# Optimization experiments

Hardware: AMD Instinct MI355X
Metric: run time of the kernel (lower is better)

The kernel has to match this reference:

```python
import math
import jax
import jax.numpy as jnp
from jax import lax
import numpy as np

D_MODEL = 1024
BATCH = 2
SEQ = 8192
DEC_BATCH = 32
DEC_SEQ = 1
PAST_LEN = 8192
PAGE_SIZE = 128

N_MEM = 256
NSA_HEADS = 8
NSA_KV_HEADS = 2
NSA_GROUP = NSA_HEADS // NSA_KV_HEADS
HEAD_DIM = 64
CMP_BLOCK = 32
CMP_STRIDE = 16
SEL_BLOCK = 64
SEL_TOP = 16
WINDOW = 512
Q_BLOCK = 128
N_KV_SLOTS = 4
FORCE_BONUS = 1e4
GLA_HEADS = 4
GLA_DK = 64
GLA_DV = 128
GLA_GATE_RANK = 16
GLA_GATE_TAU = 16.0
GLA_CHUNK = 64
X_HEADS = 4
X_HEAD_DIM = 128
N_BUCKETS = 32
MAX_DISTANCE = 128
D_FF = 2816
CONV_W = 3
N_BRANCH = 3
EPS = 1e-6
NEG_INF = -1e30
TINY = 1e-30

NSA_QW = NSA_HEADS * HEAD_DIM
NSA_KVW = 6 * NSA_KV_HEADS * HEAD_DIM
NSA_GW = 3 * NSA_HEADS
GLA_KW = GLA_HEADS * GLA_DK
GLA_VW = GLA_HEADS * GLA_DV
X_W = X_HEADS * X_HEAD_DIM
IN_SIZES = (NSA_QW, NSA_KVW, NSA_GW, GLA_KW, GLA_KW, GLA_VW, GLA_GATE_RANK, GLA_VW, X_W, N_BRANCH * D_MODEL)
D_IN = sum(IN_SIZES)


def _rmsnorm(x, g):
    xf = x.astype(jnp.float32)
    y = xf * lax.rsqrt(jnp.mean(xf * xf, axis=-1, keepdims=True) + EPS)
    return (y * g.astype(jnp.float32)).astype(x.dtype)


def _t5_bucket(rel):
    n = jnp.maximum(rel, 0)
    max_exact = N_BUCKETS // 2
    nf = jnp.maximum(n, 1).astype(jnp.float32)
    large = max_exact + (jnp.log(nf / max_exact) / math.log(MAX_DISTANCE / max_exact)
                         * (N_BUCKETS - max_exact)).astype(jnp.int32)
    return jnp.where(n < max_exact, n, jnp.minimum(large, N_BUCKETS - 1))


def _masked_softmax(s, mask, axis):
    s = jnp.where(mask, s, NEG_INF)
    m = jnp.max(s, axis=axis, keepdims=True)
    p = jnp.where(mask, jnp.exp(s - m), 0.0)
    return p / jnp.maximum(jnp.sum(p, axis=axis, keepdims=True), TINY)


def _compress(rows, pe, w1, w2):
    b, length, nkv, dh = rows.shape
    n_chunks = length // CMP_STRIDE
    n_cmp = (length - CMP_BLOCK) // CMP_STRIDE + 1
    chunks = rows[:, :n_chunks * CMP_STRIDE].reshape(b, n_chunks, CMP_STRIDE, nkv, dh)
    hid = None
    for r in range(CMP_BLOCK // CMP_STRIDE):
        sl = slice(r * CMP_STRIDE, (r + 1) * CMP_STRIDE)
        part = jnp.einsum('bcjkd,jde->bcke', chunks + pe[sl][None, None, :, None, :], w1[sl])[:, r:r + n_cmp]
        hid = part if hid is None else hid + part
    return jax.nn.gelu(hid) @ w2


def _cmp_sel_overlap(n_cmp, n_sel):
    cs = (jnp.arange(n_cmp) * CMP_STRIDE)[:, None]
    ss = (jnp.arange(n_sel) * SEL_BLOCK)[None, :]
    return ((cs < ss + SEL_BLOCK) & (cs + CMP_BLOCK > ss)).astype(jnp.float32)


def _nsa_attend(q, gates, k_cmp, v_cmp, k_sel, v_sel, k_win, v_win, q0, pw0, rel_bias):
    b, tq = q.shape[:2]
    length = k_sel.shape[1]
    lw = k_win.shape[1]
    n_cmp = k_cmp.shape[1]
    n_sel = -(-length // SEL_BLOCK)
    top = min(SEL_TOP, n_sel)
    qb = min(Q_BLOCK, tq)
    nqb = -(-tq // qb)
    tp = nqb * qb
    f32 = jnp.float32
    scale = HEAD_DIM ** -0.5

    def blocks(a):
        a = jnp.pad(a, [(0, 0), (0, tp - tq)] + [(0, 0)] * (a.ndim - 2))
        return jnp.moveaxis(a.reshape((b, nqb, qb) + a.shape[2:]), 1, 0)

    q_blk = blocks(q.reshape(b, tq, NSA_KV_HEADS, NSA_GROUP, HEAD_DIM))
    g_blk = blocks(gates.reshape(b, tq, NSA_KV_HEADS, NSA_GROUP, 3))
    pad_sel = n_sel * SEL_BLOCK - length
    ks_blk = jnp.pad(k_sel, ((0, 0), (0, pad_sel), (0, 0), (0, 0))).reshape(b, n_sel, SEL_BLOCK, NSA_KV_HEADS, HEAD_DIM)
    vs_blk = jnp.pad(v_sel, ((0, 0), (0, pad_sel), (0, 0), (0, 0))).reshape(b, n_sel, SEL_BLOCK, NSA_KV_HEADS, HEAD_DIM)
    kw_pad = jnp.pad(k_win, ((0, 0), (WINDOW, qb), (0, 0), (0, 0)))
    vw_pad = jnp.pad(v_win, ((0, 0), (WINDOW, qb), (0, 0), (0, 0)))
    kc = k_cmp.astype(f32)
    vc = v_cmp.astype(f32)
    cmp_end = jnp.arange(n_cmp) * CMP_STRIDE + (CMP_BLOCK - 1)
    sel_id = jnp.arange(n_sel)
    overlap = _cmp_sel_overlap(n_cmp, n_sel)
    bias_hg = rel_bias.astype(f32).reshape(N_BUCKETS, NSA_KV_HEADS, NSA_GROUP)
    bias_kg = jnp.transpose(bias_hg, (1, 0, 2))
    b_ix = jnp.arange(b)[:, None, None, None]
    k_ix = jnp.arange(NSA_KV_HEADS)[None, None, :, None]
    win_len = WINDOW + qb

    def one_block(args):
        n, qn, gn = args
        qs = q0 + n * qb
        tpos = qs + jnp.arange(qb)
        qf = qn.astype(f32) * scale
        s_c = jnp.einsum('bqkgd,bckd->bqkgc', qf, kc)
        bias_c = bias_hg[_t5_bucket(tpos[:, None] - cmp_end[None, :])]
        s_c = s_c + jnp.transpose(bias_c, (0, 2, 3, 1))[None]
        mask_c = (cmp_end[None, :] <= tpos[:, None])[None, :, None, None, :]
        p_c = _masked_softmax(s_c, mask_c, -1)
        o_c = jnp.einsum('bqkgc,bckd->bqkgd', p_c, vc)
        imp = jnp.einsum('bqkgc,cj->bqkj', p_c, overlap)
        tblk = (tpos // SEL_BLOCK)[:, None]
        valid = sel_id[None, :] * SEL_BLOCK <= tpos[:, None]
        forced = (sel_id[None, :] == 0) | (sel_id[None, :] == tblk) | (sel_id[None, :] == tblk - 1)
        score = jnp.where(valid[None, :, None, :],
                          imp + jnp.where(forced, FORCE_BONUS, 0.0)[None, :, None, :], NEG_INF)
        _, idx = lax.top_k(score, top)
        k_g = ks_blk[b_ix, idx, :, k_ix, :].astype(f32)
        v_g = vs_blk[b_ix, idx, :, k_ix, :].astype(f32)
        pos = idx[..., None] * SEL_BLOCK + jnp.arange(SEL_BLOCK)
        rel = tpos[None, :, None, None, None] - pos
        s_s = jnp.einsum('bqkgd,bqktsd->bqkgts', qf, k_g)
        bias_s = bias_kg[k_ix[..., None], _t5_bucket(rel)]
        s_s = s_s + jnp.moveaxis(bias_s, -1, 3)
        mask_s = ((rel >= 0) & (pos < length))[:, :, :, None]
        p_s = _masked_softmax(s_s, mask_s, (-2, -1))
        o_s = jnp.einsum('bqkgts,bqktsd->bqkgd', p_s, v_g)
        start = qs - pw0
        k_w = lax.dynamic_slice_in_dim(kw_pad, start, win_len, axis=1).astype(f32)
        v_w = lax.dynamic_slice_in_dim(vw_pad, start, win_len, axis=1).astype(f32)
        wpos = qs - WINDOW + jnp.arange(win_len)
        rel_w = tpos[:, None] - wpos[None, :]
        s_w = jnp.einsum('bqkgd,bskd->bqkgs', qf, k_w)
        s_w = s_w + jnp.transpose(bias_hg[_t5_bucket(rel_w)], (0, 2, 3, 1))[None]
        mask_w = ((rel_w >= 0) & (rel_w < WINDOW) & (wpos[None, :] >= pw0)
                  & (wpos[None, :] < pw0 + lw))[None, :, None, None, :]
        p_w = _masked_softmax(s_w, mask_w, -1)
        o_w = jnp.einsum('bqkgs,bskd->bqkgd', p_w, v_w)
        gf = gn.astype(f32)
        o = gf[..., 0:1] * o_c + gf[..., 1:2] * o_s + gf[..., 2:3] * o_w
        return o.astype(q.dtype)

    out = lax.map(one_block, (jnp.arange(nqb), q_blk, g_blk))
    return jnp.moveaxis(out, 0, 1).reshape(b, tp, NSA_HEADS, HEAD_DIM)[:, :tq]


def _gla(q, k, v, log_a, s0):
    b, t, nh, _ = q.shape
    dv = v.shape[-1]
    c = min(GLA_CHUNK, t)
    nc = -(-t // c)
    tp = nc * c

    def prep(a):
        a = jnp.pad(a.astype(jnp.float32), ((0, 0), (0, tp - t), (0, 0), (0, 0)))
        return jnp.transpose(a.reshape(b, nc, c, nh, a.shape[-1]), (1, 0, 3, 2, 4))

    causal = jnp.tril(jnp.ones((c, c), dtype=bool))[None, None, :, :, None]

    def step(s, inp):
        qc, kc, vc, ac = inp
        cb = jnp.cumsum(ac, axis=2)
        diff = cb[:, :, :, None, :] - cb[:, :, None, :, :]
        decay = jnp.exp(jnp.where(causal, diff, -jnp.inf))
        att = jnp.einsum('bhtd,bhsd,bhtsd->bhts', qc, kc, decay)
        o = jnp.einsum('bhtd,bhde->bhte', qc * jnp.exp(cb), s) + jnp.einsum('bhts,bhse->bhte', att, vc)
        last = cb[:, :, -1, :]
        s = jnp.exp(last)[..., None] * s + jnp.einsum('bhsd,bhse->bhde', kc * jnp.exp(last[:, :, None, :] - cb), vc)
        return s, o

    s_new, o = lax.scan(step, s0.astype(jnp.float32), (prep(q), prep(k), prep(v), prep(log_a)))
    o = jnp.transpose(o, (1, 0, 3, 2, 4)).reshape(b, tp, nh, dv)[:, :t]
    return o, s_new


def _conv_ffn(h, conv_past, w_up, conv_w, conv_b, w_down):
    t = h.shape[1]
    u, g = jnp.split(h @ w_up, 2, axis=-1)
    g_ext = jnp.concatenate([conv_past.astype(g.dtype), g], axis=1)
    gc = conv_b + sum(conv_w[j] * g_ext[:, j:j + t] for j in range(CONV_W))
    out = (jax.nn.gelu(gc) * u) @ w_down
    return out, g_ext[:, g_ext.shape[1] - (CONV_W - 1):]


def _memory_kv(mem, g_mem, w_mem_kv, g_x_k):
    b, m, _ = mem.shape
    kv = (_rmsnorm(mem, g_mem) @ w_mem_kv).reshape(b, m, 2, X_HEADS, X_HEAD_DIM)
    return jnp.stack([_rmsnorm(kv[:, :, 0], g_x_k), kv[:, :, 1]], axis=2)


def _layer(x, past_rows, win_past, gla_s0, conv_past, mem_kv, q0, p):
    b, t, _ = x.shape
    f32 = jnp.float32
    h = _rmsnorm(x, p['g_mix'])
    splits = [int(s) for s in np.cumsum(IN_SIZES)[:-1]]
    (nsa_q, nsa_kv, nsa_g, gla_q, gla_k, gla_v, gla_lr, gla_r, x_q, merge_g) = jnp.split(h @ p['w_in'], splits, axis=-1)

    g_k = p['g_nsa_k']
    q = _rmsnorm(nsa_q.reshape(b, t, NSA_HEADS, HEAD_DIM), p['g_nsa_q'])
    kv = nsa_kv.reshape(b, t, 6, NSA_KV_HEADS, HEAD_DIM)
    new_rows = jnp.stack([kv[:, :, 0], kv[:, :, 1], _rmsnorm(kv[:, :, 2], g_k[1]), kv[:, :, 3]], axis=2)
    new_win = jnp.stack([_rmsnorm(kv[:, :, 4], g_k[2]), kv[:, :, 5]], axis=2)
    rows = jnp.concatenate([past_rows.astype(x.dtype), new_rows], axis=1)
    win_all = jnp.concatenate([win_past.astype(x.dtype), new_win], axis=1)
    k_cmp = _rmsnorm(_compress(rows[:, :, 0], p['cmp_k_pe'], p['cmp_k_w1'], p['cmp_k_w2']), g_k[0])
    v_cmp = _compress(rows[:, :, 1], p['cmp_v_pe'], p['cmp_v_w1'], p['cmp_v_w2'])
# ... rest of the reference not shown
```

## Files before the change

### kernel.hip

```cpp
#include <hip/hip_runtime.h>
#include <hip/hip_cooperative_groups.h>
#include <cstdio>
#include <cstdint>
namespace cg = cooperative_groups;
#ifndef MK_N_LAUNCHES
#define MK_N_LAUNCHES 1
#endif
namespace pg8 {
#define PG8_LAS __attribute__((address_space(3)))
typedef unsigned short bf16_t;
typedef short bf16x8 __attribute__((ext_vector_type(8)));
typedef float f32x4 __attribute__((ext_vector_type(4)));
typedef unsigned u32x4 __attribute__((ext_vector_type(4)));
constexpr int BM = 256, BK = 64, HALF = 128, HTB = HALF * BK * 2  , STAGE_BYTES = 8 * HTB, NXCD = 8, WGM = 8;

__host__ __device__ __forceinline__ int lds_byte(int r, int c) { const int st = (r >> 4) * 2 + (c >> 5), rr = r & 15, cc = c & 31, ob = rr * 64 + cc * 2; return st * 1024 + (ob ^ (((ob >> 9) & 1) << 5)); }
__host__ __device__ __forceinline__ void stage_rc(int b, int& R, int& C) { const int st = b / 1024, sb = b % 1024, swz = sb ^ (((sb >> 9) & 1) << 5); R = (st >> 1) * 16 + swz / 64; C = (st & 1) * 32 + (swz % 64) / 2; }
__host__ __device__ __forceinline__ int perm32(int rho) { const int n = rho >> 4, i = rho & 15; return 8 * (i >> 2) + 4 * n + (i & 3); }

struct Unit { int pm, pn; };
struct Gemm { const bf16_t* A; const bf16_t* Bt; int M, N, K; };

struct StaticOrder {
    int nM, nN, nwg, G, c;
    __host__ __device__ void init(int M, int N, int G_, int c_) { nM = M / BM; nN = N / BM; nwg = nM * nN; G = G_; c = c_; }
    __host__ __device__ bool next(int i, Unit& u) const {
        const long L = (long)i * G + c; if (L >= nwg) return false;
        int wgid = (int)L; { const int q = nwg / NXCD, r = nwg % NXCD, xcd = wgid % NXCD, off = wgid / NXCD; wgid = (xcd < r ? xcd * (q + 1) : r * (q + 1) + (xcd - r) * q) + off; }
        const int nig = WGM * nN, gid = wgid / nig, fm = gid * WGM, gsz = (nM - fm) < WGM ? (nM - fm) : WGM;
        u.pm = fm + ((wgid % nig) % gsz); u.pn = (wgid % nig) / gsz; return true;
    }
    __device__ __forceinline__ void a_ready(const Unit&) const {}
    __device__ __forceinline__ void done(const Unit&) const {}
};

__device__ __forceinline__ unsigned cvt_pk_bf16(float lo, float hi) { unsigned r; asm volatile("v_cvt_pk_bf16_f32 %0, %1, %2" : "=v"(r) : "v"(lo), "v"(hi)); return r; }
// ... 67 lines not shown
    const float* X1; float* yp; float* ys;
    __device__ __forceinline__ void operator()(const f32x4 (&acc)[2][2][4][2], const Unit& u, int wr, int wc, int fr, int fq) const {
        const int row0 = u.pm * BM + wr * 64 + fr, col0 = u.pn * BM + wc * 32 + 8 * fq;
#pragma unroll
        for (int ai = 0; ai < 2; ++ai)
#pragma unroll
            for (int m = 0; m < 4; ++m) { const int row = row0 + ai * HALF + m * 16;
                float* yr = row < 16384 ? yp + (size_t)row * 1024 : (row < 16416 ? ys + (size_t)(row - 16384) * 1024 : nullptr);
                if (!yr) continue;
#pragma unroll
                for (int bj = 0; bj < 2; ++bj) { const int col = col0 + bj * HALF;
                    const f32x4 x0 = *(const f32x4*)(X1 + (size_t)row * 1024 + col), x1 = *(const f32x4*)(X1 + (size_t)row * 1024 + col + 4);
                    *(f32x4*)(yr + col) = acc[ai][bj][m][0] + x0; *(f32x4*)(yr + col + 4) = acc[ai][bj][m][1] + x1; } }
    }
};
template <class Epi, class Sched, bool ALIGN_EPI = false, bool SP2 = false>
__device__ __forceinline__ void gemm_phase(PG8_LAS unsigned char* lds, const Gemm g, const Sched& S, const Epi& E, const int wid) {
    unsigned z_ = 0u; asm volatile("" : "+v"(z_));
    const int lane = (int)__builtin_amdgcn_mbcnt_hi(~0u, __builtin_amdgcn_mbcnt_lo(~0u, z_)), tid = wid * 64 + lane, wr = wid >> 2, wc = wid & 3, fr = lane & 15, fq = lane >> 4;
    const int K = g.K, nt = K / BK;
    unsigned voffA[2], voffB[2];
#pragma unroll
    for (int i = 0; i < 2; ++i) { int R, C; stage_rc(tid * 16 + i * 8192, R, C); const int Rb = Epi::PERM ? ((R & ~31) + perm32(R & 31)) : R;
        voffA[i] = (unsigned)(R * K + C) * 2u; voffB[i] = (unsigned)(Rb * K + C) * 2u; }
    const size_t kstep = (size_t)(BK * 2);
    const size_t hstep = (size_t)HALF * K * 2;
    const size_t tstep = 2 * hstep;
    const unsigned ldsw = (unsigned)wid * 1024u;
    const int aoff = lds_byte(wr * 64 + fr, fq * 8), boff = lds_byte(wc * 32 + fr, fq * 8);
#define PG8_SA(b, h) (((b) * 2 + (h)) * HTB)
#define PG8_SB(b, h) ((4 + (b) * 2 + (h)) * HTB)
#define PG8_STAGE(bufoff, gbase, voff) do { _Pragma("unroll") for (int _i = 0; _i < 2; ++_i) \
        __builtin_amdgcn_global_load_lds((const unsigned*)((const char*)(gbase) + (voff)[_i]), (PG8_LAS unsigned*)(lds + (bufoff) + ldsw + _i * 8192), 16, 0, 0); } while (0)
#define PG8_LDA(dst, b, h) do { _Pragma("unroll") for (int m = 0; m < 4; ++m) _Pragma("unroll") for (int k = 0; k < 2; ++k) dst[m][k] = *(const PG8_LAS bf16x8*)(lds + PG8_SA(b, h) + aoff + m * 2048 + k * 1024); } while (0)
#define PG8_LDB(dst, b, h) do { _Pragma("unroll") for (int n = 0; n < 2; ++n) _Pragma("unroll") for (int k = 0; k < 2; ++k) dst[n][k] = *(const PG8_LAS bf16x8*)(lds + PG8_SB(b, h) + boff + n * 2048 + k * 1024); } while (0)
#define PG8_MMA(ai, bj, At, Bt) do { __builtin_amdgcn_s_setprio(1); _Pragma("unroll") for (int m = 0; m < 4; ++m) _Pragma("unroll") for (int n = 0; n < 2; ++n) _Pragma("unroll") for (int k = 0; k < 2; ++k) \
        acc[ai][bj][m][n] = __builtin_amdgcn_mfma_f32_16x16x32_bf16(Bt[n][k], At[m][k], acc[ai][bj][m][n], 0, 0, 0); __builtin_amdgcn_s_setprio(0); } while (0)
#define PG8_WAIT_V(n) asm volatile("s_waitcnt vmcnt(" #n ")" ::: "memory")
#define PG8_WAIT_L(n) asm volatile("s_waitcnt lgkmcnt(" #n ")" ::: "memory")
#define PG8_BAR __builtin_amdgcn_s_barrier()
#define PG8_SCHED __builtin_amdgcn_sched_barrier(0)
    Unit cur, nxt; int ui = 0;
    if (!S.next(0, cur)) return;
    f32x4 acc[2][2][4][2];
#pragma unroll
    for (int a = 0; a < 2; ++a)
#pragma unroll
        for (int b = 0; b < 2; ++b)
#pragma unroll
            for (int m = 0; m < 4; ++m)
#pragma unroll
                for (int n = 0; n < 2; ++n) acc[a][b][m][n] = (f32x4){0.f, 0.f, 0.f, 0.f};
    bf16x8 At[4][2], B0[2][2], B1[2][2];
    const char* cA = (const char*)g.A + (size_t)cur.pm * tstep; const char* cB = (const char*)g.Bt + (size_t)cur.pn * tstep;
    S.a_ready(cur);
    if constexpr (SP2) {
        PG8_STAGE(PG8_SB(0, 0), cB, voffB); PG8_STAGE(PG8_SB(0, 1), cB + hstep, voffB); PG8_STAGE(PG8_SA(0, 0), cA, voffA); PG8_STAGE(PG8_SA(0, 1), cA + hstep, voffA);
        if (wr == 1) PG8_BAR;
        PG8_WAIT_V(2); PG8_BAR;
        PG8_STAGE(PG8_SB(1, 0), cB + kstep, voffB); PG8_STAGE(PG8_SA(1, 0), cA + kstep, voffA); PG8_STAGE(PG8_SB(1, 1), cB + hstep + kstep, voffB);
        PG8_WAIT_V(6); PG8_BAR;
    } else {
        PG8_STAGE(PG8_SB(0, 0), cB, voffB); PG8_STAGE(PG8_SA(0, 0), cA, voffA); PG8_STAGE(PG8_SB(0, 1), cB + hstep, voffB); PG8_STAGE(PG8_SA(0, 1), cA + hstep, voffA);
        if (wr == 1) PG8_BAR;
        PG8_WAIT_V(4); PG8_BAR;
        PG8_STAGE(PG8_SB(1, 0), cB + kstep, voffB); PG8_STAGE(PG8_SA(1, 0), cA + kstep, voffA); PG8_STAGE(PG8_SB(1, 1), cB + hstep + kstep, voffB);
        PG8_WAIT_V(6); PG8_BAR;
    }
    for (;;) {
        const bool has_next = S.next(ui + 1, nxt);
        const char* nA = has_next ? (const char*)g.A + (size_t)nxt.pm * tstep : cA; const char* nB = has_next ? (const char*)g.Bt + (size_t)nxt.pn * tstep : cB;
        for (int t = 0; t < nt; t += 2) {
            const bool last = (t == nt - 2);
            const char* a1 = cA + (size_t)(t + 1) * kstep;
            const char* a2 = last ? nA : cA + (size_t)(t + 2) * kstep; const char* b2 = last ? nB : cB + (size_t)(t + 2) * kstep;
            const char* a3 = a2 + kstep; const char* b3 = b2 + kstep;
            if (last && has_next) S.a_ready(nxt);
            if constexpr (SP2) {
            PG8_LDB(B0, 0, 0); PG8_LDB(B1, 0, 1); PG8_SCHED; PG8_LDA(At, 0, 0); PG8_STAGE(PG8_SA(1, 1), a1 + hstep, voffA);
            PG8_WAIT_V(8); PG8_WAIT_L(0); PG8_BAR; PG8_MMA(0, 0, At, B0); PG8_MMA(0, 1, At, B1); PG8_BAR; PG8_SCHED;
            PG8_LDA(At, 0, 1); PG8_STAGE(PG8_SB(0, 0), b2, voffB); PG8_STAGE(PG8_SB(0, 1), b2 + hstep, voffB); PG8_STAGE(PG8_SA(0, 0), a2, voffA);
            PG8_WAIT_V(8); PG8_WAIT_L(0); PG8_BAR; PG8_MMA(1, 0, At, B0); PG8_MMA(1, 1, At, B1); PG8_BAR; PG8_SCHED;
            PG8_LDB(B0, 1, 0); PG8_LDB(B1, 1, 1); PG8_SCHED; PG8_LDA(At, 1, 0); PG8_STAGE(PG8_SA(0, 1), a2 + hstep, voffA);
            PG8_WAIT_V(8); PG8_WAIT_L(0); PG8_BAR; PG8_MMA(0, 0, At, B0); PG8_MMA(0, 1, At, B1); PG8_BAR; PG8_SCHED;
            PG8_LDA(At, 1, 1); PG8_STAGE(PG8_SB(1, 0), b3, voffB); PG8_STAGE(PG8_SB(1, 1), b3 + hstep, voffB); PG8_STAGE(PG8_SA(1, 0), a3, voffA);
            PG8_WAIT_V(8); PG8_WAIT_L(0); PG8_BAR; PG8_MMA(1, 0, At, B0); PG8_MMA(1, 1, At, B1); PG8_BAR; PG8_SCHED;
// ... 220 lines not shown
        }
    }
    __syncthreads();
}

struct Frame {
    LAS unsigned char* lds;
    int wave, G, bid, gw, NGW;
    const float* const* in; float* out; unsigned char* ws;
};
#define WSP(T_, off) ((T_*)(F.ws + (off)))
__device__ __forceinline__ int lane_id_() { unsigned z = 0u; asm volatile("" : "+v"(z)); return (int)__builtin_amdgcn_mbcnt_hi(~0u, __builtin_amdgcn_mbcnt_lo(~0u, z)); }
#define LANE_ lane_id_()
#define TID_ (F.wave * 64 + lane_id_())

__device__ __forceinline__ void transpose_item(const float* W, int K, int N, bf16* WT, const float* kscale, LAS float* scr, int item, int nblk, int lane) {
    const int kb = item / nblk, nb = item % nblk, k0 = 64 * kb, n0 = 32 * nb;
#pragma unroll
    for (int i = 0; i < 8; ++i) { const int kk = 8 * i + (lane >> 3); const int n = n0 + 4 * (lane & 7);
        f32x4 v = n < N ? *(const f32x4*)(W + (size_t)(k0 + kk) * N + n) : (f32x4){0.f, 0.f, 0.f, 0.f}; if (kscale) v = v * kscale[k0 + kk];
        LAS float* d = scr + kk * 33 + 4 * (lane & 7); d[0] = v[0]; d[1] = v[1]; d[2] = v[2]; d[3] = v[3]; }
    asm volatile("s_waitcnt lgkmcnt(0)" ::: "memory");
    const int c = lane & 7;
#pragma unroll
    for (int j = 0; j < 4; ++j) { const int n = (lane >> 3) + 8 * j; const LAS float* s = scr + (8 * c) * 33 + n;
        u32x4 o; o.x = pk2(s[0 * 33], s[1 * 33]); o.y = pk2(s[2 * 33], s[3 * 33]); o.z = pk2(s[4 * 33], s[5 * 33]); o.w = pk2(s[6 * 33], s[7 * 33]);
        *(u32x4*)(WT + (size_t)(n0 + n) * K + k0 + 8 * c) = o; }
    asm volatile("s_waitcnt lgkmcnt(0)" ::: "memory");
}
__device__ __forceinline__ void rms_row_to_bf16(const float* xrow, const float* g, bf16* orow, int lane) {
    unsigned long long* o8 = (unsigned long long*)orow + lane;
    if (!xrow) {
#pragma unroll
        for (int j = 0; j < 4; ++j) o8[64 * j] = 0ull;
        return; }
    const f32x4* xr = (const f32x4*)xrow + lane; const f32x4* gr = (const f32x4*)g + lane;
    f32x4 v[4]; float s = 0.f;
#pragma unroll
    for (int j = 0; j < 4; ++j) { v[j] = xr[64 * j]; s += (v[j].x * v[j].x + v[j].y * v[j].y) + (v[j].z * v[j].z + v[j].w * v[j].w); }
    const float rs = rsqrtf(wave_sum(s) * (1.f / 1024.f) + EPS);
#pragma unroll
    for (int j = 0; j < 4; ++j) { const f32x4 gg = gr[64 * j]; const f32x4 y = v[j] * rs * gg;
        o8[64 * j] = (unsigned long long)pk2(y.x, y.y) | ((unsigned long long)pk2(y.z, y.w) << 32); }
}
__device__ __forceinline__ void p0_prologue(Frame& F) {
    LAS float* scr = (LAS float*)(F.lds + F.wave * 16384);
    const int gw = F.gw, NGW = F.NGW;
    constexpr int IT_IN = 16 * 208, IT_MEM = 16 * 32, IT_BR = 8 * 32, IT_O = 16 * 32, IT_UP = 16 * 176, IT_DOWN = 44 * 32, IT_W1 = 32 * 2, IT_W2 = 1 * 2;
    constexpr int NITEMS = IT_IN + IT_MEM + 3 * IT_BR + IT_O + IT_UP + IT_DOWN + 2 * IT_W1 + 2 * IT_W2;
    const int ipw = (NITEMS + NGW - 1) / NGW;
    for (int it = gw * ipw; it < NITEMS && it < (gw + 1) * ipw; ++it) {
        int r = it;
        if (r < IT_UP) { transpose_item(F.in[I_WUP], 1024, DUP, WSP(bf16, WS_WTUP), F.in[I_GFFN], scr, r, 176, LANE_); continue; } r -= IT_UP;
        if (r < IT_IN) { transpose_item(F.in[I_WIN], 1024, DIN, WSP(bf16, WS_WTIN), nullptr, scr, r, 208, LANE_); continue; } r -= IT_IN;
        if (r < IT_DOWN) { transpose_item(F.in[I_WDOWN], DFF, 1024, WSP(bf16, WS_WTDOWN), nullptr, scr, r, 32, LANE_); continue; } r -= IT_DOWN;
        if (r < IT_MEM) { transpose_item(F.in[I_WMEM], 1024, 1024, WSP(bf16, WS_WTMEM), nullptr, scr, r, 32, LANE_); continue; } r -= IT_MEM;
        if (r < IT_O) { transpose_item(F.in[I_WO], 1024, 1024, WSP(bf16, WS_WTO), nullptr, scr, r, 32, LANE_); continue; } r -= IT_O;
        if (r < IT_BR) { transpose_item(F.in[I_WNSA], 512, 1024, WSP(bf16, WS_WTNSA), nullptr, scr, r, 32, LANE_); continue; } r -= IT_BR;
        if (r < IT_BR) { transpose_item(F.in[I_WGLA], 512, 1024, WSP(bf16, WS_WTGLA), nullptr, scr, r, 32, LANE_); continue; } r -= IT_BR;
        if (r < IT_BR) { transpose_item(F.in[I_WX], 512, 1024, WSP(bf16, WS_WTX), nullptr, scr, r, 32, LANE_); continue; } r -= IT_BR;
        if (r < IT_W1) { transpose_item(F.in[I_CKW1], 2048, 64, WSP(bf16, WS_W1T), nullptr, scr, r, 2, LANE_); continue; } r -= IT_W1;
        if (r < IT_W1) { transpose_item(F.in[I_CVW1], 2048, 64, WSP(bf16, WS_W1T) + 64 * 2048, nullptr, scr, r, 2, LANE_); continue; } r -= IT_W1;
        if (r < IT_W2) { transpose_item(F.in[I_CKW2], 64, 64, WSP(bf16, WS_W2T), nullptr, scr, r, 2, LANE_); continue; } r -= IT_W2;
        transpose_item(F.in[I_CVW2], 64, 64, WSP(bf16, WS_W2T) + 64 * 64, nullptr, scr, r, 2, LANE_);
    }
    for (int m = gw; m < MPAD + 512; m += NGW) {
        if (m < MPAD) { const float* xr = m < NTOKP ? F.in[I_XP] + (size_t)m * 1024 : (m < NTOK ? F.in[I_XS] + (size_t)(m - NTOKP) * 1024 : nullptr);
            rms_row_to_bf16(xr, F.in[I_GMIX], WSP(bf16, WS_XN) + (size_t)m * 1024, LANE_); }
// ... 798 lines not shown
                                     return ckv + (((size_t)pt[pos >> 7] * 128 + (pos & 127)) * 4 + 2) * 128 + kv * 64; },
        [&](int n) -> const float* { const int pos = 64 * sidx[n >> 6] + (n & 63); if (pos >= T) return nkv + 128;
                                     return ckv + (((size_t)pt[pos >> 7] * 128 + (pos & 127)) * 4 + 3) * 128 + kv * 64; },
        [&](int n) { return T - (64 * sidx[n >> 6] + (n & 63)); }, ob + 256);
    } else {
    sample_segment(F, 512, kv,
        [&](int n) -> const float* { return n < 511 ? cwin + (size_t)(n + 1) * 256 + kv * 64 : nkv + 256; },
        [&](int n) -> const float* { return n < 511 ? cwin + (size_t)(n + 1) * 256 + 128 + kv * 64 : nkv + 384; },
        [&](int n) { return 511 - n; }, ob + 512);
    }
    if (TID_ < 256) { const int g = TID_ >> 6, d = TID_ & 63, h = kv * 4 + g; const float* gt = WSP(float, WS_GATES) + (size_t)tok * 24 + h * 3;
        const float v = part == 0 ? gt[0] * ob[TID_] + gt[1] * ob[256 + TID_] : gt[2] * ob[512 + TID_];
        atomicAdd(WSP(float, WS_ONS) + (size_t)b * 512 + h * 64 + d, v); }
}

__device__ __forceinline__ void p6_conv(Frame& F) {
    const bf16* ug = WSP(bf16, WS_UG); bf16* act = WSP(bf16, WS_ACT);
    const float* cw = F.in[I_CONVW]; const float* cb = F.in[I_CONVB]; const float* sconv = F.in[I_SCONV];
    constexpr int NG = DFF / 8, RSEG = 64, NSEGP = NTOKP / RSEG, NITEM = NG * (NSEGP + 1);
    { const float* x1s = WSP(float, WS_X1S); float* ys = F.out + O_YS; for (int i = F.bid * NTHR + TID_; i < SB * 1024; i += F.G * NTHR) ys[i] = x1s[i]; }
    for (int it = F.bid * NTHR + TID_; it < NITEM; it += F.G * NTHR) {
        const int seg = it / NG, c0 = 8 * (it % NG);
        float w0[8], w1[8], w2[8], bb[8];
#pragma unroll
        for (int i = 0; i < 8; ++i) { w0[i] = cw[c0 + i]; w1[i] = cw[DFF + c0 + i]; w2[i] = cw[2 * DFF + c0 + i]; bb[i] = cb[c0 + i]; }
        if (seg < NSEGP) {
            const int row0 = seg * RSEG, t0 = row0 & (T - 1);
            float g0[8], g1[8];
            if (t0 >= 2) { unpack8(*(const u32x4*)(ug + (size_t)(row0 - 2) * DUP + DFF + c0), g0); unpack8(*(const u32x4*)(ug + (size_t)(row0 - 1) * DUP + DFF + c0), g1); }
            else {
#pragma unroll
                for (int i = 0; i < 8; ++i) { g0[i] = 0.f; g1[i] = 0.f; } }
#pragma unroll 4
            for (int rr = 0; rr < RSEG; ++rr) { const int row = row0 + rr; float u[8], g2[8], a[8];
                unpack8(*(const u32x4*)(ug + (size_t)row * DUP + c0), u); unpack8(*(const u32x4*)(ug + (size_t)row * DUP + DFF + c0), g2);
#pragma unroll
                for (int i = 0; i < 8; ++i) { a[i] = gelu_tanh(bb[i] + w0[i] * g0[i] + w1[i] * g1[i] + w2[i] * g2[i]) * u[i]; g0[i] = g1[i]; g1[i] = g2[i]; }
                *(u32x4*)(act + (size_t)row * DFF + c0) = pack8(a); }
            if (t0 + RSEG == T) { float* o = F.out + O_CONVP + (size_t)(row0 >> 13) * 2 * DFF + c0;
#pragma unroll
                for (int i = 0; i < 8; ++i) { o[i] = g0[i]; o[DFF + i] = g1[i]; } }
        } else {
            for (int sb = 0; sb < SB; ++sb) { const int row = NTOKP + sb; float u[8], g2[8], g0[8], g1[8], a[8];
                unpack8(*(const u32x4*)(ug + (size_t)row * DUP + c0), u); unpack8(*(const u32x4*)(ug + (size_t)row * DUP + DFF + c0), g2);
#pragma unroll
                for (int i = 0; i < 8; ++i) { g0[i] = sconv[((size_t)sb * 2 + 0) * DFF + c0 + i]; g1[i] = sconv[((size_t)sb * 2 + 1) * DFF + c0 + i]; }
                float* o = F.out + O_CONVS + (size_t)sb * 2 * DFF + c0;
#pragma unroll
                for (int i = 0; i < 8; ++i) { o[i] = g1[i]; o[DFF + i] = g2[i]; a[i] = gelu_tanh(bb[i] + w0[i] * g0[i] + w1[i] * g1[i] + w2[i] * g2[i]) * u[i]; }
                *(u32x4*)(act + (size_t)row * DFF + c0) = pack8(a); }
            for (int row = NTOK; row < MPAD; ++row) *(u32x4*)(act + (size_t)row * DFF + c0) = (u32x4){0u, 0u, 0u, 0u};
        }
    }
}

template <bool A_F32>
__device__ __forceinline__ void skinny_mma(f32x4 (&acc)[2], float (&ssq)[2], const void* A, int lda, const bf16* Bt, int K, int n0, int k0, int nks, int r, int q) {
    acc[0] = (f32x4){0.f, 0.f, 0.f, 0.f}; acc[1] = acc[0]; ssq[0] = 0.f; ssq[1] = 0.f;
#pragma unroll 4
    for (int ks = 0; ks < nks; ++ks) { const int k = k0 + 32 * ks + 8 * q;
        const bf16x8 a = ldfrag(Bt + (size_t)(n0 + r) * K + k);
#pragma unroll
        for (int mt = 0; mt < 2; ++mt) { bf16x8 bfr;
            if (A_F32) { const float* p = (const float*)A + (size_t)(16 * mt + r) * lda + k; const f32x4 x0 = *(const f32x4*)p, x1 = *(const f32x4*)(p + 4);
                ssq[mt] += (x0[0] * x0[0] + x0[1] * x0[1]) + (x0[2] * x0[2] + x0[3] * x0[3]) + (x1[0] * x1[0] + x1[1] * x1[1]) + (x1[2] * x1[2] + x1[3] * x1[3]); bfr = frag_pk(x0, x1); }
            else bfr = ldfrag((const bf16*)A + (size_t)(16 * mt + r) * lda + k);
            acc[mt] = MFMA16(a, bfr, acc[mt]); } }
}
__device__ __forceinline__ void s5_merge(Frame& F, int t) {
    const int lane = LANE_, r = lane & 15, q = lane >> 4, br = t >> 7, nt = (t >> 1) & 63, kc = t & 1;
// ... 7 lines not shown
    for (int mt = 0; mt < 2; ++mt) { const int m = 16 * mt + r; const u32x2 g = *(const u32x2*)(gate + (size_t)m * DINP + 16 * nt + 4 * q);
        float* d = ms + (size_t)m * 1024 + 16 * nt + 4 * q;
        atomicAdd(d + 0, acc[mt][0] * sigmoidf_(bflo(g.x))); atomicAdd(d + 1, acc[mt][1] * sigmoidf_(bfhi(g.x)));
        atomicAdd(d + 2, acc[mt][2] * sigmoidf_(bflo(g.y))); atomicAdd(d + 3, acc[mt][3] * sigmoidf_(bfhi(g.y))); }
}
__device__ __forceinline__ void s6_wo(Frame& F, int t) {
    const int lane = LANE_, r = lane & 15, q = lane >> 4, nt = t >> 2, kc = t & 3;
    f32x4 acc[2]; float ssq[2]; skinny_mma<true>(acc, ssq, WSP(float, WS_MS), 1024, WSP(bf16, WS_WTO), 1024, 16 * nt, 256 * kc, 8, r, q);
    float* x1s = WSP(float, WS_X1S);
#pragma unroll
    for (int mt = 0; mt < 2; ++mt) { float* d = x1s + (size_t)(16 * mt + r) * 1024 + 16 * nt + 4 * q;
#pragma unroll
        for (int i = 0; i < 4; ++i) atomicAdd(d + i, acc[mt][i]); }
}
__device__ __forceinline__ void s7_up(Frame& F, int t) {
    const int lane = LANE_, r = lane & 15, q = lane >> 4;
    f32x4 acc[2]; float ssq[2]; skinny_mma<true>(acc, ssq, WSP(float, WS_X1S), 1024, WSP(bf16, WS_WTUP), 1024, 16 * t, 0, 32, r, q);
    bf16* ug = WSP(bf16, WS_UG) + (size_t)NTOKP * DUP;
#pragma unroll
    for (int mt = 0; mt < 2; ++mt) { float s = ssq[mt]; s += __shfl_xor(s, 16); s += __shfl_xor(s, 32); const float rs = rsqrtf(s * (1.f / 1024.f) + EPS);
        u32x2 w; w.x = pk2(acc[mt][0] * rs, acc[mt][1] * rs); w.y = pk2(acc[mt][2] * rs, acc[mt][3] * rs);
        *(u32x2*)(ug + (size_t)(16 * mt + r) * DUP + 16 * t + 4 * q) = w; }
}
__device__ __forceinline__ void s9_down(Frame& F, int t) {
    const int lane = LANE_, r = lane & 15, q = lane >> 4, nt = t / 11, kc = t % 11;
    f32x4 acc[2]; float ssq[2]; skinny_mma<false>(acc, ssq, WSP(bf16, WS_ACT) + (size_t)NTOKP * DFF, DFF, WSP(bf16, WS_WTDOWN), DFF, 16 * nt, 256 * kc, 8, r, q);
    float* ys = F.out + O_YS;
#pragma unroll
    for (int mt = 0; mt < 2; ++mt) { float* d = ys + (size_t)(16 * mt + r) * 1024 + 16 * nt + 4 * q;
#pragma unroll
        for (int i = 0; i < 4; ++i) atomicAdd(d + i, acc[mt][i]); }
}

constexpr int N_PHASES = 10;
__global__ void __launch_bounds__(NTHR, 2) mega_fwd(Args args) {
    extern __shared__ __attribute__((aligned(16))) unsigned char lds_raw[];
    cg::grid_group grid = cg::this_grid();
    Frame F;
    F.lds = (LAS unsigned char*)lds_raw;
    F.wave = __builtin_amdgcn_readfirstlane((int)(threadIdx.x >> 6));
    F.G = gridDim.x; F.bid = blockIdx.x; F.gw = F.bid * NWAVES + F.wave; F.NGW = F.G * NWAVES;
    F.in = args.in; F.out = args.out; F.ws = args.ws;
    const int lo = args.ph_lo, hi = args.ph_hi, sub = args.sub;
    volatile LAS unsigned* xst = (volatile LAS unsigned*)(F.lds + 152640);
    if (threadIdx.x < 2) xst[threadIdx.x] = 0u;
    __syncthreads();
    XcdBarrier xbar; xbar.bar = (unsigned*)(args.ws + WS_CTL); xbar.x = 0; xbar.st = xst;
    if (lo == 0 && hi == N_PHASES) xbar = xcd_barrier_post((unsigned*)(args.ws + WS_CTL), xst);
#define SUB(i) ((sub >> (i)) & 1)
// ... 80 lines not shown
          pg8::gemm_phase<pg8::EpiMerge<1>, SO, true, true>(F.lds, g, S, E, F.wave); }
        __syncthreads();
        { pg8::Gemm g{WSP(bf16, WS_OX), WSP(bf16, WS_WTX), NTOKP, 1024, 512}; SO S; S.init(NTOKP, 1024, F.G, F.bid);
          pg8::EpiMerge<1> E{gate + 2048, DINP, WSP(bf16, WS_MERGED), 1024};
          pg8::gemm_phase<pg8::EpiMerge<1>, SO, true, true>(F.lds, g, S, E, F.wave); }
    }
    SEAM(5);
    if (IN(6)) {
        for (int t = F.gw; t < 256; t += F.NGW) s6_wo(F, t);
        pg8::Gemm g{WSP(bf16, WS_MERGED), WSP(bf16, WS_WTO), NTOKP, 1024, 1024}; SO S; S.init(NTOKP, 1024, F.G, F.bid);
        pg8::EpiWo E{F.in[I_XP], F.in[I_XS], WSP(float, WS_X1), WSP(bf16, WS_X1B), WSP(float, WS_SSQ)};
        pg8::gemm_phase<pg8::EpiWo, SO, true, true>(F.lds, g, S, E, F.wave);
    }
    SEAM(6);
    if (IN(7)) {
        for (int t = F.gw; t < 352; t += F.NGW) s7_up(F, t);
        pg8::Gemm g{WSP(bf16, WS_X1B), WSP(bf16, WS_WTUP), NTOKP, DUP, 1024}; SO S; S.init(NTOKP, DUP, F.G, F.bid);
        pg8::EpiStore E{WSP(bf16, WS_UG), DUP, WSP(float, WS_SSQ)};
        pg8::gemm_phase<pg8::EpiStore, SO, true, true>(F.lds, g, S, E, F.wave);
    }
    SEAM(7);
    REP(8) if (IN(8)) { p6_conv(F); }
    SEAM(8);
    if (IN(9)) {
        for (int t = F.gw; t < 704; t += F.NGW) s9_down(F, t);
        pg8::Gemm g{WSP(bf16, WS_ACT), WSP(bf16, WS_WTDOWN), NTOKP, 1024, DFF}; SO S; S.init(NTOKP, 1024, F.G, F.bid);
        pg8::EpiDown E{WSP(float, WS_X1), F.out + O_Y, F.out + O_YS};
        pg8::gemm_phase<pg8::EpiDown, SO, true, true>(F.lds, g, S, E, F.wave);
    }
#undef IN
#undef SEAM
}

extern "C" void kernel_launch(void* const* d_in, const int* in_sizes, int n_in, void* d_out, int out_size, void* d_ws, size_t ws_size, hipStream_t stream) {
    static int grid = 0;
    if (grid == 0) {
        if (n_in != N_IN || (size_t)out_size != O_END || ws_size < WS_END) {
            fprintf(stderr, "kernel_launch: built for %d inputs, %zu outputs, >= %zu bytes of workspace; got %d, %d, %zu\n", (int)N_IN, (size_t)O_END, (size_t)WS_END, n_in, out_size, ws_size); grid = -1; return; }
        int dev = 0, cus = 0, per_cu = 0;
// ... 29 lines not shown
```

Before: 1.718 ms.

## Fuse causal depthwise conv and GELU gating into the up-projection GEMM epilogue

The up-projection weight columns are interleaved so each 256-wide output tile holds matching u and g channels. The GEMM epilogue then computes the causal conv3 with DPP lane rotations plus a small LDS halo exchange, applies GELU times u, and writes the activation directly. This removes the separate conv phase, one grid-wide barrier, and the round trip of the u/g intermediate through memory. In exchange, row tiles now advance by 254 rows so they overlap by two, adding redundant GEMM rows and extra tiles (65 row blocks). The epilogue also becomes heavier, and the decode-path conv moves into the skinny up kernel.

```diff
diff --git a/kernel.hip b/kernel.hip
--- a/kernel.hip
+++ b/kernel.hip
@@ -19,7 +19,7 @@
 __host__ __device__ __forceinline__ int perm32(int rho) { const int n = rho >> 4, i = rho & 15; return 8 * (i >> 2) + 4 * n + (i & 3); }
 
 struct Unit { int pm, pn; };
-struct Gemm { const bf16_t* A; const bf16_t* Bt; int M, N, K; };
+struct Gemm { const bf16_t* A; const bf16_t* Bt; int M, N, K; int rstep = 256; };
 
 struct StaticOrder {
     int nM, nN, nwg, G, c;
@@ -117,6 +117,59 @@
                     *(f32x4*)(yr + col) = acc[ai][bj][m][0] + x0; *(f32x4*)(yr + col + 4) = acc[ai][bj][m][1] + x1; } }
     }
 };
+
+__device__ __forceinline__ float gelu_tanh_e(float x) { const float u = 0.7978845608028654f * (x + 0.044715f * x * x * x); const float ex = __expf(2.0f * u); return 0.5f * x * (2.0f - 2.0f / (ex + 1.0f)); }
+typedef unsigned u32x2_e __attribute__((ext_vector_type(2)));
+struct EpiUpConv {
+    static constexpr bool PERM = true, AFTER_DRAIN = false;
+    bf16_t* ACT; const float* ssq; const float* cw; const float* cb; float* convp; PG8_LAS u32x4* xbuf;
+    __device__ __forceinline__ void operator()(const f32x4 (&acc)[2][2][4][2], const Unit& u, int wr, int wc, int fr, int fq) const {
+        constexpr int DFF_ = 2816, T_ = 8192, NTOK_ = 16384;
+        const int base = 254 * u.pm, c0 = 128 * u.pn + 32 * wc + 8 * fq, lane = fq * 16 + fr;
+        u32x4 gp[2][4]; float rs[2][4];
+#pragma unroll
+        for (int ai = 0; ai < 2; ++ai)
+#pragma unroll
+            for (int m = 0; m < 4; ++m) { const int t = base + ai * HALF + wr * 64 + m * 16 + fr;
+                const float rsv = t < NTOK_ ? rsqrtf(ssq[t] * (1.0f / 1024.0f) + 1e-6f) : 0.f; rs[ai][m] = rsv;
+                const f32x4 g0 = acc[ai][1][m][0] * rsv, g1 = acc[ai][1][m][1] * rsv;
+                gp[ai][m].x = cvt_pk_bf16(g0[0], g0[1]); gp[ai][m].y = cvt_pk_bf16(g0[2], g0[3]); gp[ai][m].z = cvt_pk_bf16(g1[0], g1[1]); gp[ai][m].w = cvt_pk_bf16(g1[2], g1[3]); }
+        if (fr >= 14) {
+#pragma unroll
+            for (int ai = 0; ai < 2; ++ai) xbuf[((ai * 2 + wr) * 2 + (fr - 14)) * 16 + 4 * wc + fq] = gp[ai][3]; }
+        asm volatile("s_waitcnt lgkmcnt(0)" ::: "memory"); __builtin_amdgcn_s_barrier(); asm volatile("" ::: "memory");
+#define ROR1(v) ((unsigned)__builtin_amdgcn_update_dpp(0, (int)(v), 0x121, 0xf, 0xf, false))
+#define ROR2(v) ((unsigned)__builtin_amdgcn_update_dpp(0, (int)(v), 0x122, 0xf, 0xf, false))
+#pragma unroll
+        for (int hf = 0; hf < 2; ++hf) {
+            const int ch = c0 + 4 * hf;
+            const f32x4 w0 = *(const f32x4*)(cw + ch), w1 = *(const f32x4*)(cw + DFF_ + ch), w2 = *(const f32x4*)(cw + 2 * DFF_ + ch), bb = *(const f32x4*)(cb + ch);
+#pragma unroll
+            for (int ai = 0; ai < 2; ++ai)
+#pragma unroll
+                for (int m = 0; m < 4; ++m) { const int lr = ai * HALF + wr * 64 + m * 16 + fr, t = base + lr, tt = t & (T_ - 1), grp = ai * 2 + wr;
+                    const unsigned cx = hf ? gp[ai][m].z : gp[ai][m].x, cy = hf ? gp[ai][m].w : gp[ai][m].y;
+                    const unsigned sAx = ROR1(cx), sAy = ROR1(cy), sBx = ROR2(cx), sBy = ROR2(cy);
+                    unsigned pAx = 0u, pAy = 0u, pBx = 0u, pBy = 0u;
+                    if (m > 0) { const unsigned px = hf ? gp[ai][m > 0 ? m - 1 : 0].z : gp[ai][m > 0 ? m - 1 : 0].x, py = hf ? gp[ai][m > 0 ? m - 1 : 0].w : gp[ai][m > 0 ? m - 1 : 0].y;
+                        pAx = ROR1(px); pAy = ROR1(py); pBx = ROR2(px); pBy = ROR2(py); }
+                    else if (grp > 0) { const u32x4 xa = xbuf[((grp - 1) * 2 + 1) * 16 + 4 * wc + fq], xb = xbuf[((grp - 1) * 2 + (fr == 0 ? 0 : 1)) * 16 + 4 * wc + fq];
+                        pAx = hf ? xa.z : xa.x; pAy = hf ? xa.w : xa.y; pBx = hf ? xb.z : xb.x; pBy = hf ? xb.w : xb.y; }
+                    unsigned h1x = fr >= 1 ? sAx : pAx, h1y = fr >= 1 ? sAy : pAy, h2x = fr >= 2 ? sBx : pBx, h2y = fr >= 2 ? sBy : pBy;
+                    if (tt == 0) { h1x = 0u; h1y = 0u; h2x = 0u; h2y = 0u; } else if (tt == 1) { h2x = 0u; h2y = 0u; }
+                    const float rsv = rs[ai][m];
+                    const f32x4 uu = acc[ai][0][m][hf] * rsv;
+                    const f32x4 g2 = (f32x4){bflo(cx), bfhi(cx), bflo(cy), bfhi(cy)}, g1 = (f32x4){bflo(h1x), bfhi(h1x), bflo(h1y), bfhi(h1y)}, g0 = (f32x4){bflo(h2x), bfhi(h2x), bflo(h2y), bfhi(h2y)};
+                    const f32x4 gc = bb + w0 * g0 + w1 * g1 + w2 * g2;
+                    const bool live = t < NTOK_ && !(u.pm > 0 && lr < 2);
+                    if (live) { u32x2_e w; w.x = cvt_pk_bf16(gelu_tanh_e(gc[0]) * uu[0], gelu_tanh_e(gc[1]) * uu[1]); w.y = cvt_pk_bf16(gelu_tanh_e(gc[2]) * uu[2], gelu_tanh_e(gc[3]) * uu[3]);
+                        *(u32x2_e*)(ACT + (size_t)t * DFF_ + ch) = w;
+                        if (tt >= T_ - 2) *(f32x4*)(convp + ((size_t)(t >> 13) * 2 + (tt - (T_ - 2))) * DFF_ + ch) = acc[ai][1][m][hf] * rsv; } }
+        }
+#undef ROR1
+#undef ROR2
+    }
+};
 template <class Epi, class Sched, bool ALIGN_EPI = false, bool SP2 = false>
 __device__ __forceinline__ void gemm_phase(PG8_LAS unsigned char* lds, const Gemm g, const Sched& S, const Epi& E, const int wid) {
     unsigned z_ = 0u; asm volatile("" : "+v"(z_));
@@ -129,6 +182,7 @@
     const size_t kstep = (size_t)(BK * 2);
     const size_t hstep = (size_t)HALF * K * 2;
     const size_t tstep = 2 * hstep;
+    const size_t tstepA = (size_t)g.rstep * K * 2;
     const unsigned ldsw = (unsigned)wid * 1024u;
     const int aoff = lds_byte(wr * 64 + fr, fq * 8), boff = lds_byte(wc * 32 + fr, fq * 8);
 #define PG8_SA(b, h) (((b) * 2 + (h)) * HTB)
@@ -155,7 +209,7 @@
 #pragma unroll
                 for (int n = 0; n < 2; ++n) acc[a][b][m][n] = (f32x4){0.f, 0.f, 0.f, 0.f};
     bf16x8 At[4][2], B0[2][2], B1[2][2];
-    const char* cA = (const char*)g.A + (size_t)cur.pm * tstep; const char* cB = (const char*)g.Bt + (size_t)cur.pn * tstep;
+    const char* cA = (const char*)g.A + (size_t)cur.pm * tstepA; const char* cB = (const char*)g.Bt + (size_t)cur.pn * tstep;
     S.a_ready(cur);
     if constexpr (SP2) {
         PG8_STAGE(PG8_SB(0, 0), cB, voffB); PG8_STAGE(PG8_SB(0, 1), cB + hstep, voffB); PG8_STAGE(PG8_SA(0, 0), cA, voffA); PG8_STAGE(PG8_SA(0, 1), cA + hstep, voffA);
@@ -172,7 +226,7 @@
     }
     for (;;) {
         const bool has_next = S.next(ui + 1, nxt);
-        const char* nA = has_next ? (const char*)g.A + (size_t)nxt.pm * tstep : cA; const char* nB = has_next ? (const char*)g.Bt + (size_t)nxt.pn * tstep : cB;
+        const char* nA = has_next ? (const char*)g.A + (size_t)nxt.pm * tstepA : cA; const char* nB = has_next ? (const char*)g.Bt + (size_t)nxt.pn * tstep : cB;
         for (int t = 0; t < nt; t += 2) {
             const bool last = (t == nt - 2);
             const char* a1 = cA + (size_t)(t + 1) * kstep;
@@ -423,8 +477,10 @@
 #define LANE_ lane_id_()
 #define TID_ (F.wave * 64 + lane_id_())
 
+__device__ __host__ __forceinline__ int upmap(int n) { return n < 2816 ? (n >> 7) * 256 + (n & 127) : ((n - 2816) >> 7) * 256 + 128 + ((n - 2816) & 127); }
+template <bool UPMAP = false>
 __device__ __forceinline__ void transpose_item(const float* W, int K, int N, bf16* WT, const float* kscale, LAS float* scr, int item, int nblk, int lane) {
-    const int kb = item / nblk, nb = item % nblk, k0 = 64 * kb, n0 = 32 * nb;
+    const int kb = item / nblk, nb = item % nblk, k0 = 64 * kb, n0 = 32 * nb, n0d = UPMAP ? upmap(n0) : n0;
 #pragma unroll
     for (int i = 0; i < 8; ++i) { const int kk = 8 * i + (lane >> 3); const int n = n0 + 4 * (lane & 7);
         f32x4 v = n < N ? *(const f32x4*)(W + (size_t)(k0 + kk) * N + n) : (f32x4){0.f, 0.f, 0.f, 0.f}; if (kscale) v = v * kscale[k0 + kk];
@@ -434,7 +490,7 @@
 #pragma unroll
     for (int j = 0; j < 4; ++j) { const int n = (lane >> 3) + 8 * j; const LAS float* s = scr + (8 * c) * 33 + n;
         u32x4 o; o.x = pk2(s[0 * 33], s[1 * 33]); o.y = pk2(s[2 * 33], s[3 * 33]); o.z = pk2(s[4 * 33], s[5 * 33]); o.w = pk2(s[6 * 33], s[7 * 33]);
-        *(u32x4*)(WT + (size_t)(n0 + n) * K + k0 + 8 * c) = o; }
+        *(u32x4*)(WT + (size_t)(n0d + n) * K + k0 + 8 * c) = o; }
     asm volatile("s_waitcnt lgkmcnt(0)" ::: "memory");
 }
 __device__ __forceinline__ void rms_row_to_bf16(const float* xrow, const float* g, bf16* orow, int lane) {
@@ -460,7 +516,7 @@
     const int ipw = (NITEMS + NGW - 1) / NGW;
     for (int it = gw * ipw; it < NITEMS && it < (gw + 1) * ipw; ++it) {
         int r = it;
-        if (r < IT_UP) { transpose_item(F.in[I_WUP], 1024, DUP, WSP(bf16, WS_WTUP), F.in[I_GFFN], scr, r, 176, LANE_); continue; } r -= IT_UP;
+        if (r < IT_UP) { transpose_item<true>(F.in[I_WUP], 1024, DUP, WSP(bf16, WS_WTUP), F.in[I_GFFN], scr, r, 176, LANE_); continue; } r -= IT_UP;
         if (r < IT_IN) { transpose_item(F.in[I_WIN], 1024, DIN, WSP(bf16, WS_WTIN), nullptr, scr, r, 208, LANE_); continue; } r -= IT_IN;
         if (r < IT_DOWN) { transpose_item(F.in[I_WDOWN], DFF, 1024, WSP(bf16, WS_WTDOWN), nullptr, scr, r, 32, LANE_); continue; } r -= IT_DOWN;
         if (r < IT_MEM) { transpose_item(F.in[I_WMEM], 1024, 1024, WSP(bf16, WS_WTMEM), nullptr, scr, r, 32, LANE_); continue; } r -= IT_MEM;
@@ -1289,46 +1345,6 @@
         atomicAdd(WSP(float, WS_ONS) + (size_t)b * 512 + h * 64 + d, v); }
 }
 
-__device__ __forceinline__ void p6_conv(Frame& F) {
-    const bf16* ug = WSP(bf16, WS_UG); bf16* act = WSP(bf16, WS_ACT);
-    const float* cw = F.in[I_CONVW]; const float* cb = F.in[I_CONVB]; const float* sconv = F.in[I_SCONV];
-    constexpr int NG = DFF / 8, RSEG = 64, NSEGP = NTOKP / RSEG, NITEM = NG * (NSEGP + 1);
-    { const float* x1s = WSP(float, WS_X1S); float* ys = F.out + O_YS; for (int i = F.bid * NTHR + TID_; i < SB * 1024; i += F.G * NTHR) ys[i] = x1s[i]; }
-    for (int it = F.bid * NTHR + TID_; it < NITEM; it += F.G * NTHR) {
-        const int seg = it / NG, c0 = 8 * (it % NG);
-        float w0[8], w1[8], w2[8], bb[8];
-#pragma unroll
-        for (int i = 0; i < 8; ++i) { w0[i] = cw[c0 + i]; w1[i] = cw[DFF + c0 + i]; w2[i] = cw[2 * DFF + c0 + i]; bb[i] = cb[c0 + i]; }
-        if (seg < NSEGP) {
-            const int row0 = seg * RSEG, t0 = row0 & (T - 1);
-            float g0[8], g1[8];
-            if (t0 >= 2) { unpack8(*(const u32x4*)(ug + (size_t)(row0 - 2) * DUP + DFF + c0), g0); unpack8(*(const u32x4*)(ug + (size_t)(row0 - 1) * DUP + DFF + c0), g1); }
-            else {
-#pragma unroll
-                for (int i = 0; i < 8; ++i) { g0[i] = 0.f; g1[i] = 0.f; } }
-#pragma unroll 4
-            for (int rr = 0; rr < RSEG; ++rr) { const int row = row0 + rr; float u[8], g2[8], a[8];
-                unpack8(*(const u32x4*)(ug + (size_t)row * DUP + c0), u); unpack8(*(const u32x4*)(ug + (size_t)row * DUP + DFF + c0), g2);
-#pragma unroll
-                for (int i = 0; i < 8; ++i) { a[i] = gelu_tanh(bb[i] + w0[i] * g0[i] + w1[i] * g1[i] + w2[i] * g2[i]) * u[i]; g0[i] = g1[i]; g1[i] = g2[i]; }
-                *(u32x4*)(act + (size_t)row * DFF + c0) = pack8(a); }
-            if (t0 + RSEG == T) { float* o = F.out + O_CONVP + (size_t)(row0 >> 13) * 2 * DFF + c0;
-#pragma unroll
-                for (int i = 0; i < 8; ++i) { o[i] = g0[i]; o[DFF + i] = g1[i]; } }
-        } else {
-            for (int sb = 0; sb < SB; ++sb) { const int row = NTOKP + sb; float u[8], g2[8], g0[8], g1[8], a[8];
-                unpack8(*(const u32x4*)(ug + (size_t)row * DUP + c0), u); unpack8(*(const u32x4*)(ug + (size_t)row * DUP + DFF + c0), g2);
-#pragma unroll
-                for (int i = 0; i < 8; ++i) { g0[i] = sconv[((size_t)sb * 2 + 0) * DFF + c0 + i]; g1[i] = sconv[((size_t)sb * 2 + 1) * DFF + c0 + i]; }
-                float* o = F.out + O_CONVS + (size_t)sb * 2 * DFF + c0;
-#pragma unroll
-                for (int i = 0; i < 8; ++i) { o[i] = g1[i]; o[DFF + i] = g2[i]; a[i] = gelu_tanh(bb[i] + w0[i] * g0[i] + w1[i] * g1[i] + w2[i] * g2[i]) * u[i]; }
-                *(u32x4*)(act + (size_t)row * DFF + c0) = pack8(a); }
-            for (int row = NTOK; row < MPAD; ++row) *(u32x4*)(act + (size_t)row * DFF + c0) = (u32x4){0u, 0u, 0u, 0u};
-        }
-    }
-}
-
 template <bool A_F32>
 __device__ __forceinline__ void skinny_mma(f32x4 (&acc)[2], float (&ssq)[2], const void* A, int lda, const bf16* Bt, int K, int n0, int k0, int nks, int r, int q) {
     acc[0] = (f32x4){0.f, 0.f, 0.f, 0.f}; acc[1] = acc[0]; ssq[0] = 0.f; ssq[1] = 0.f;
@@ -1366,13 +1382,22 @@
         for (int i = 0; i < 4; ++i) atomicAdd(d + i, acc[mt][i]); }
 }
 __device__ __forceinline__ void s7_up(Frame& F, int t) {
-    const int lane = LANE_, r = lane & 15, q = lane >> 4;
-    f32x4 acc[2]; float ssq[2]; skinny_mma<true>(acc, ssq, WSP(float, WS_X1S), 1024, WSP(bf16, WS_WTUP), 1024, 16 * t, 0, 32, r, q);
-    bf16* ug = WSP(bf16, WS_UG) + (size_t)NTOKP * DUP;
-#pragma unroll
-    for (int mt = 0; mt < 2; ++mt) { float s = ssq[mt]; s += __shfl_xor(s, 16); s += __shfl_xor(s, 32); const float rs = rsqrtf(s * (1.f / 1024.f) + EPS);
-        u32x2 w; w.x = pk2(acc[mt][0] * rs, acc[mt][1] * rs); w.y = pk2(acc[mt][2] * rs, acc[mt][3] * rs);
-        *(u32x2*)(ug + (size_t)(16 * mt + r) * DUP + 16 * t + 4 * q) = w; }
+    const int lane = LANE_, r = lane & 15, q = lane >> 4, c0 = 16 * t + 4 * q;
+    f32x4 au[2], ag[2]; float ssq[2], ssq2[2];
+    skinny_mma<true>(au, ssq, WSP(float, WS_X1S), 1024, WSP(bf16, WS_WTUP), 1024, upmap(16 * t), 0, 32, r, q);
+    skinny_mma<true>(ag, ssq2, WSP(float, WS_X1S), 1024, WSP(bf16, WS_WTUP), 1024, upmap(DFF + 16 * t), 0, 32, r, q);
+    const float* cw = F.in[I_CONVW]; const float* cb = F.in[I_CONVB]; const float* sconv = F.in[I_SCONV];
+    const f32x4 w0 = *(const f32x4*)(cw + c0), w1 = *(const f32x4*)(cw + DFF + c0), w2 = *(const f32x4*)(cw + 2 * DFF + c0), bb = *(const f32x4*)(cb + c0);
+#pragma unroll
+    for (int mt = 0; mt < 2; ++mt) { const int sb = 16 * mt + r; float s = ssq[mt]; s += __shfl_xor(s, 16); s += __shfl_xor(s, 32); const float rs = rsqrtf(s * (1.f / 1024.f) + EPS);
+        const f32x4 g2 = ag[mt] * rs, uu = au[mt] * rs;
+        const f32x4 g0 = *(const f32x4*)(sconv + ((size_t)sb * 2 + 0) * DFF + c0), g1 = *(const f32x4*)(sconv + ((size_t)sb * 2 + 1) * DFF + c0);
+        float* o = F.out + O_CONVS + (size_t)sb * 2 * DFF + c0; *(f32x4*)o = g1; *(f32x4*)(o + DFF) = g2;
+        float a[4];
+#pragma unroll
+        for (int i = 0; i < 4; ++i) a[i] = gelu_tanh(bb[i] + w0[i] * g0[i] + w1[i] * g1[i] + w2[i] * g2[i]) * uu[i];
+        u32x2 w; w.x = pk2(a[0], a[1]); w.y = pk2(a[2], a[3]);
+        *(u32x2*)(WSP(bf16, WS_ACT) + (size_t)(NTOKP + sb) * DFF + c0) = w; }
 }
 __device__ __forceinline__ void s9_down(Frame& F, int t) {
     const int lane = LANE_, r = lane & 15, q = lane >> 4, nt = t / 11, kc = t % 11;
@@ -1384,7 +1409,7 @@
         for (int i = 0; i < 4; ++i) atomicAdd(d + i, acc[mt][i]); }
 }
 
-constexpr int N_PHASES = 10;
+constexpr int N_PHASES = 9;
 __global__ void __launch_bounds__(NTHR, 2) mega_fwd(Args args) {
     extern __shared__ __attribute__((aligned(16))) unsigned char lds_raw[];
     cg::grid_group grid = cg::this_grid();
@@ -1495,15 +1520,14 @@
     }
     SEAM(6);
     if (IN(7)) {
-        for (int t = F.gw; t < 352; t += F.NGW) s7_up(F, t);
-        pg8::Gemm g{WSP(bf16, WS_X1B), WSP(bf16, WS_WTUP), NTOKP, DUP, 1024}; SO S; S.init(NTOKP, DUP, F.G, F.bid);
-        pg8::EpiStore E{WSP(bf16, WS_UG), DUP, WSP(float, WS_SSQ)};
-        pg8::gemm_phase<pg8::EpiStore, SO, true, true>(F.lds, g, S, E, F.wave);
+        { const float* x1s = WSP(float, WS_X1S); float* ys = F.out + O_YS; for (int i = F.bid * NTHR + TID_; i < SB * 1024; i += F.G * NTHR) ys[i] = x1s[i]; }
+        for (int t = F.gw; t < 176; t += F.NGW) s7_up(F, t);
+        pg8::Gemm g{WSP(bf16, WS_X1B), WSP(bf16, WS_WTUP), 65 * 256, DUP, 1024, 254}; SO S; S.init(65 * 256, DUP, F.G, F.bid);
+        pg8::EpiUpConv E{WSP(bf16, WS_ACT), WSP(float, WS_SSQ), F.in[I_CONVW], F.in[I_CONVB], F.out + O_CONVP, (LAS pg8::u32x4*)(F.lds + RING_BYTES)};
+        pg8::gemm_phase<pg8::EpiUpConv, SO, true, true>(F.lds, g, S, E, F.wave);
     }
     SEAM(7);
-    REP(8) if (IN(8)) { p6_conv(F); }
-    SEAM(8);
-    if (IN(9)) {
+    if (IN(8)) {
         for (int t = F.gw; t < 704; t += F.NGW) s9_down(F, t);
         pg8::Gemm g{WSP(bf16, WS_ACT), WSP(bf16, WS_WTDOWN), NTOKP, 1024, DFF}; SO S; S.init(NTOKP, 1024, F.G, F.bid);
         pg8::EpiDown E{WSP(float, WS_X1), F.out + O_Y, F.out + O_YS};
```

New measurement: 1.705 ms. About the same (-0.8%).
